# Optimization experiments

Measured on AMD Instinct MI355X. Metric: run time of the kernel, lower is better.

The kernel has to match this reference:

```python
import jax, jax.numpy as jnp
from jax import lax

D_MODEL = 2048
BATCH = 1
SEQ = 8192
DEPTH = 2

GRID_W = 64
CTX_LEN = 256
HEAD_DIM = 128
N_HEADS = D_MODEL // HEAD_DIM
NA_HEADS = N_HEADS // 2
NA_WIN_H = 8
NA_WIN_W = 16
SW_HEADS = N_HEADS - NA_HEADS
SW_KV_HEADS = 2
SW_RADIUS = 128
GQA_HEADS = N_HEADS
GQA_KV_HEADS = 4
BLOCK = 128
D_FF = ((8 * D_MODEL // 3 + 255) // 256) * 256
MACARON_WEIGHT = 0.5
ROPE_THETA = 10000.0
EPS = 1e-6
NEG_INF = -1e30
N_MOD = 9
N_EVEN = (DEPTH + 1) // 2
N_ODD = DEPTH // 2
AB_IN = (NA_HEADS + SW_HEADS + 2 * NA_HEADS + 2 * SW_KV_HEADS) * HEAD_DIM
C_IN = (GQA_HEADS + 2 * GQA_KV_HEADS) * HEAD_DIM
ATTN_SCALE = HEAD_DIM ** -0.5


def rms_norm(x, g):
    xf = x.astype(jnp.float32)
    y = xf * lax.rsqrt(jnp.mean(xf * xf, axis=-1, keepdims=True) + EPS)
    return (y * g.astype(jnp.float32)).astype(x.dtype)


def modulate(x, g, shift, scale):
    return rms_norm(x, g) * (1 + scale) + shift


def heads(t, n):
    return t.reshape(t.shape[:-1] + (n, HEAD_DIM))


def swiglu(h, w_gate, w_up, w_down):
    return (jax.nn.silu(h @ w_gate) * (h @ w_up)) @ w_down


def axial_rope_tables(n_tokens):
    t = jnp.arange(n_tokens)
    row = (t // GRID_W).astype(jnp.float32)
    col = (t % GRID_W).astype(jnp.float32)
    axis_dim = HEAD_DIM // 2
    inv = ROPE_THETA ** (-jnp.arange(0, axis_dim, 2, dtype=jnp.float32) / axis_dim)
    ang = jnp.concatenate([row[:, None] * inv, col[:, None] * inv], axis=-1)
    return jnp.cos(ang), jnp.sin(ang)


def apply_rope(x, cos, sin):
    x1, x2 = jnp.split(x.astype(jnp.float32), 2, axis=-1)
    c = cos[None, :, None, :]
    s = sin[None, :, None, :]
    return jnp.concatenate([x1 * c - x2 * s, x1 * s + x2 * c], axis=-1).astype(x.dtype)


def ctx_self_attention(q, k, v, sink=None):
    B, L, Hq, d = q.shape
    Hk = k.shape[2]
    G = Hq // Hk
    qg = q.reshape(B, L, Hk, G, d)
    s = jnp.einsum('blkgd,bmkd->bkglm', qg, k).astype(jnp.float32) * ATTN_SCALE
    if sink is not None:
        sk = jnp.broadcast_to(sink.reshape(Hk, G)[None, :, :, None, None].astype(jnp.float32), s.shape[:-1] + (1,))
        s = jnp.concatenate([s, sk], axis=-1)
    p = jax.nn.softmax(s, axis=-1)[..., :L].astype(v.dtype)
    o = jnp.einsum('bkglm,bmkd->blkgd', p, v)
    return o.reshape(B, L, Hq * d)


def neighbourhood_attention(q, k, v, kc, vc, rel_bias):
    B, S, H, d = q.shape
    rows = S // GRID_W
    wh = min(NA_WIN_H, rows)
    ww = NA_WIN_W
    n_win = wh * ww
    col = jnp.arange(GRID_W)
    cs = jnp.clip(col - ww // 2, 0, GRID_W - ww)
    col_idx = cs[:, None] + jnp.arange(ww)[None, :]
    dc = col_idx - col[:, None]

    def row_block(r):
        rs = jnp.clip(r - wh // 2, 0, rows - wh)
        row_idx = rs + jnp.arange(wh)
        dr = row_idx - r
        tok = (row_idx[None, :, None] * GRID_W + col_idx[:, None, :]).reshape(GRID_W, n_win)
        kw = jnp.take(k, tok, axis=1)
        vw = jnp.take(v, tok, axis=1)
        qr = lax.dynamic_slice_in_dim(q, r * GRID_W, GRID_W, axis=1)
        bias = rel_bias[:, dr[None, :, None] + NA_WIN_H - 1, dc[:, None, :] + NA_WIN_W - 1]
        bias = bias.reshape(H, GRID_W, n_win).astype(jnp.float32)
        s_win = jnp.einsum('bqhd,bqnhd->bhqn', qr, kw).astype(jnp.float32) * ATTN_SCALE + bias[None]
        s_ctx = jnp.einsum('bqhd,bmhd->bhqm', qr, kc).astype(jnp.float32) * ATTN_SCALE
        p = jax.nn.softmax(jnp.concatenate([s_win, s_ctx], axis=-1), axis=-1).astype(v.dtype)
        return (jnp.einsum('bhqn,bqnhd->bqhd', p[..., :n_win], vw)
                + jnp.einsum('bhqm,bmhd->bqhd', p[..., n_win:], vc))

    out = lax.map(row_block, jnp.arange(rows))
    return out.transpose(1, 0, 2, 3, 4).reshape(B, S, H * d)


def sliding_window_attention(q, k, v, kc, vc, sink):
    B, S, Hq, d = q.shape
    Hk = k.shape[2]
    G = Hq // Hk
    L = kc.shape[1]
    nb = S // BLOCK
    pad = ((0, 0), (BLOCK, BLOCK), (0, 0), (0, 0))

    def bands(t):
        tp = jnp.pad(t, pad).reshape(B, nb + 2, BLOCK, Hk, d)
        return jnp.concatenate([tp[:, :-2], tp[:, 1:-1], tp[:, 2:]], axis=2)

    kb = bands(k)
    vb = bands(v)
    qb = q.reshape(B, nb, BLOCK, Hk, G, d)
    s_win = jnp.einsum('bnikgd,bnjkd->bnkgij', qb, kb).astype(jnp.float32) * ATTN_SCALE
    i = jnp.arange(BLOCK)[:, None]
    j = jnp.arange(3 * BLOCK)[None, :]
    rel = j - BLOCK - i
    kpos = jnp.arange(nb)[:, None] * BLOCK - BLOCK + jnp.arange(3 * BLOCK)[None, :]
    valid = (jnp.abs(rel) <= SW_RADIUS)[None] & ((kpos >= 0) & (kpos < S))[:, None, :]
    s_win = jnp.where(valid[None, :, None, None], s_win, NEG_INF)
    s_ctx = jnp.einsum('bnikgd,bmkd->bnkgim', qb, kc).astype(jnp.float32) * ATTN_SCALE
    s_sink = jnp.broadcast_to(sink.reshape(Hk, G)[None, None, :, :, None, None].astype(jnp.float32),
                              s_win.shape[:-1] + (1,))
    p = jax.nn.softmax(jnp.concatenate([s_win, s_ctx, s_sink], axis=-1), axis=-1).astype(v.dtype)
    nw = 3 * BLOCK
    o = (jnp.einsum('bnkgij,bnjkd->bnikgd', p[..., :nw], vb)
         + jnp.einsum('bnkgim,bmkd->bnikgd', p[..., nw:nw + L], vc))
    return o.reshape(B, S, Hq * d)


def dense_block_attention(q, k, v, kc, vc):
    B, S, Hq, d = q.shape
    Hk = k.shape[2]
    G = Hq // Hk
    nb = S // BLOCK
    kk = jnp.concatenate([k, kc], axis=1)
    vv = jnp.concatenate([v, vc], axis=1)
    qb = q.reshape(B, nb, BLOCK, Hk, G, d).transpose(1, 0, 2, 3, 4, 5)

    def blk(qi):
        s = jnp.einsum('bikgd,bjkd->bkgij', qi, kk).astype(jnp.float32) * ATTN_SCALE
        p = jax.nn.softmax(s, axis=-1).astype(vv.dtype)
        return jnp.einsum('bkgij,bjkd->bikgd', p, vv)

    o = lax.map(blk, qb)
    return o.transpose(1, 0, 2, 3, 4, 5).reshape(B, S, Hq * d)


def mixer_na_sw(h, hc, w_in, w_out, na_qg, na_kg, rel_bias, sw_qg, sw_kg, sink, cos, sin, with_ctx):
    qa_d = NA_HEADS * HEAD_DIM
    q_d = qa_d + SW_HEADS * HEAD_DIM
    kva = NA_HEADS * HEAD_DIM
    kvb = SW_KV_HEADS * HEAD_DIM

    def q_split(p):
        qa = rms_norm(heads(p[..., :qa_d], NA_HEADS), na_qg)
        qb = rms_norm(heads(p[..., qa_d:], SW_HEADS), sw_qg)
        return qa, qb

    def kv_split(p):
        ka = rms_norm(heads(p[..., :kva], NA_HEADS), na_kg)
        va = heads(p[..., kva:2 * kva], NA_HEADS)
        kb = rms_norm(heads(p[..., 2 * kva:2 * kva + kvb], SW_KV_HEADS), sw_kg)
        vb = heads(p[..., 2 * kva + kvb:], SW_KV_HEADS)
        return ka, va, kb, vb

    p = h @ w_in
    qa, qb = q_split(p[..., :q_d])
    ka, va, kb, vb = kv_split(p[..., q_d:])
    qb = apply_rope(qb, cos, sin)
    kb = apply_rope(kb, cos, sin)
    ka_c, va_c, kb_c, vb_c = kv_split(hc @ w_in[:, q_d:])
    o_a = neighbourhood_attention(qa, ka, va, ka_c, va_c, rel_bias)
    o_b = sliding_window_attention(qb, kb, vb, kb_c, vb_c, sink)
    out = jnp.concatenate([o_a, o_b], axis=-1) @ w_out
    out_c = None
    if with_ctx:
        qa_c, qb_c = q_split(hc @ w_in[:, :q_d])
        out_c = jnp.concatenate([ctx_self_attention(qa_c, ka_c, va_c),
                                 ctx_self_attention(qb_c, kb_c, vb_c, sink)], axis=-1) @ w_out
    return out, out_c


def mixer_gqa(h, hc, w_in, w_out, q_gain, k_gain, cos, sin, with_ctx):
    qd = GQA_HEADS * HEAD_DIM
    kd = GQA_KV_HEADS * HEAD_DIM
    p = h @ w_in
    q = apply_rope(rms_norm(heads(p[..., :qd], GQA_HEADS), q_gain), cos, sin)
    k = apply_rope(rms_norm(heads(p[..., qd:qd + kd], GQA_KV_HEADS), k_gain), cos, sin)
    v = heads(p[..., qd + kd:], GQA_KV_HEADS)
    pc = hc @ w_in[:, qd:]
    kc = rms_norm(heads(pc[..., :kd], GQA_KV_HEADS), k_gain)
    vc = heads(pc[..., kd:], GQA_KV_HEADS)
    out = dense_block_attention(q, k, v, kc, vc) @ w_out
    out_c = None
    if with_ctx:
        qc = rms_norm(heads(hc @ w_in[:, :qd], GQA_HEADS), q_gain)
        out_c = ctx_self_attention(qc, kc, vc) @ w_out
    return out, out_c


def setup_inputs(seed: int = 0) -> dict:
    key = jax.random.key(seed)
    ks = jax.random.split(key, 24)
    f32 = jnp.float32
    nrm = lambda k, shape, s: jax.random.normal(k, shape, f32) * s
    gain = lambda k, shape: 1.0 + 0.02 * jax.random.normal(k, shape, f32)
    return {
        'x': nrm(ks[0], (BATCH, SEQ, D_MODEL), 1.0),
        'c': nrm(ks[1], (BATCH, D_MODEL), 1.0),
        'ctx': nrm(ks[2], (BATCH, CTX_LEN, D_MODEL), 1.0),
        'c_ctx': nrm(ks[3], (D_MODEL,), 1.0),
        'adaln_w': nrm(ks[4], (DEPTH, D_MODEL, N_MOD * D_MODEL), 0.5 * D_MODEL ** -0.5),
        'adaln_b': nrm(ks[5], (DEPTH, N_MOD * D_MODEL), 0.02),
        'norm_g': gain(ks[6], (DEPTH, 3, D_MODEL)),
        'ffn_w_gate': nrm(ks[7], (DEPTH, 2, D_MODEL, D_FF), D_MODEL ** -0.5),
        'ffn_w_up': nrm(ks[8], (DEPTH, 2, D_MODEL, D_FF), D_MODEL ** -0.5),
        'ffn_w_down': nrm(ks[9], (DEPTH, 2, D_FF, D_MODEL), D_FF ** -0.5),
        'ab_w_in': nrm(ks[10], (N_EVEN, D_MODEL, AB_IN), D_MODEL ** -0.5),
        'ab_w_out': nrm(ks[11], (N_EVEN, N_HEADS * HEAD_DIM, D_MODEL), (N_HEADS * HEAD_DIM) ** -0.5),
        'na_q_gain': gain(ks[12], (N_EVEN, HEAD_DIM)),
        'na_k_gain': gain(ks[13], (N_EVEN, HEAD_DIM)),
        'na_rel_bias': nrm(ks[14], (N_EVEN, NA_HEADS, 2 * NA_WIN_H - 1, 2 * NA_WIN_W - 1), 0.1),
        'sw_q_gain': gain(ks[15], (N_EVEN, HEAD_DIM)),
        'sw_k_gain': gain(ks[16], (N_EVEN, HEAD_DIM)),
        'sw_sink': nrm(ks[17], (N_EVEN, SW_HEADS), 0.5),
        'gqa_w_in': nrm(ks[18], (N_ODD, D_MODEL, C_IN), D_MODEL ** -0.5),
        'gqa_w_out': nrm(ks[19], (N_ODD, GQA_HEADS * HEAD_DIM, D_MODEL), (GQA_HEADS * HEAD_DIM) ** -0.5),
        'gqa_q_gain': gain(ks[20], (N_ODD, HEAD_DIM)),
        'gqa_k_gain': gain(ks[21], (N_ODD, HEAD_DIM)),
    }


def reference(x, c, ctx, c_ctx, adaln_w, adaln_b, norm_g, ffn_w_gate, ffn_w_up, ffn_w_down,
              ab_w_in, ab_w_out, na_q_gain, na_k_gain, na_rel_bias, sw_q_gain, sw_k_gain, sw_sink,
              gqa_w_in, gqa_w_out, gqa_q_gain, gqa_k_gain):
    S = x.shape[1]
    cos, sin = axial_rope_tables(S)
    xc = ctx
    for i in range(DEPTH):
        with_ctx = i < DEPTH - 1
        m = [t[:, None, :] for t in jnp.split(jax.nn.silu(c) @ adaln_w[i] + adaln_b[i], N_MOD, axis=-1)]
        mc = jnp.split(jax.nn.silu(c_ctx) @ adaln_w[i] + adaln_b[i], N_MOD, axis=-1)
        wa = (ffn_w_gate[i, 0], ffn_w_up[i, 0], ffn_w_down[i, 0])
        x = x + MACARON_WEIGHT * m[2] * swiglu(modulate(x, norm_g[i, 0], m[0], m[1]), *wa)
        xc = xc + MACARON_WEIGHT * mc[2] * swiglu(modulate(xc, norm_g[i, 0], mc[0], mc[1]), *wa)
# ... rest of the reference not shown
```

## Files before the change

### kernel.hip

```cpp
#include <hip/hip_runtime.h>
#include <hip/hip_cooperative_groups.h>
#include <cstdio>
#include <cstdint>
namespace cg = cooperative_groups;

#ifndef REPMASK
#define REPMASK 0
#endif
#ifndef MK_MULTI
#define MK_MULTI 0
#endif

constexpr int SEQ = 8192, CTXL = 256, MT = SEQ + CTXL, DM = 2048, FF = 5632, NMODV = 9 * DM;
constexpr int AB_IN = 4608, C_IN = 3072, GRIDW = 64;
constexpr float EPS = 1e-6f;
constexpr int NPHASE = 21;
constexpr int NSPLIT_DOWN = 22, NT_SPLIT_DOWN = 4;
constexpr int NSPLIT_OUT = 16, NT_SPLIT_OUT = 2;

constexpr size_t MiB = 1u << 20;
constexpr size_t WS_MOD = 0;
constexpr size_t WS_BAR = 512 * 1024, BAR_BYTES = 16384;
constexpr size_t WS_XC = 1 * MiB;
constexpr size_t WS_PART = 4 * MiB;
constexpr size_t WS_H = 52 * MiB;
constexpr size_t WS_O = 88 * MiB;
constexpr size_t WS_P = 124 * MiB;
constexpr size_t WS_A = 200 * MiB;
constexpr size_t WS_WGU = 292 * MiB;
constexpr size_t WS_WD = 468 * MiB;
constexpr size_t WS_WABIN = 556 * MiB;
constexpr size_t WS_WABOUT = 574 * MiB;
constexpr size_t WS_WGIN = 582 * MiB;
constexpr size_t WS_WGOUT = 594 * MiB;
constexpr size_t WS_END = 602 * MiB;
constexpr size_t WGU_ELEMS = (size_t)2 * FF * DM, WD_ELEMS = (size_t)DM * FF;

constexpr int LDS_BYTES = 143360;
constexpr int XCH_OFF = 131072;
constexpr int MISC_OFF = 141312;

typedef unsigned short bf16_t;
typedef short bf16x8 __attribute__((ext_vector_type(8)));
typedef short s16x4 __attribute__((ext_vector_type(4)));
typedef float f32x4 __attribute__((ext_vector_type(4)));
typedef float f32x2 __attribute__((ext_vector_type(2)));
typedef float f32x16 __attribute__((ext_vector_type(16)));
typedef unsigned u32x4 __attribute__((ext_vector_type(4)));
typedef unsigned u32x2 __attribute__((ext_vector_type(2)));
#define LAS __attribute__((address_space(3)))

__device__ __forceinline__ unsigned cvt_pk_bf16(float lo, float hi) { unsigned r; asm volatile("v_cvt_pk_bf16_f32 %0, %1, %2" : "=v"(r) : "v"(lo), "v"(hi)); return r; }
__device__ __forceinline__ int TID() { int t = threadIdx.x; asm volatile("" : "+v"(t)); return t; }
__device__ __forceinline__ int BID() { int b = blockIdx.x; asm volatile("" : "+s"(b)); return b; }
__device__ __forceinline__ float bf2f(unsigned short b) { return __uint_as_float(((unsigned)b) << 16); }
__device__ __forceinline__ float wave_sum(float v) {
#pragma unroll
    for (int o = 1; o < 64; o <<= 1) v += __shfl_xor(v, o);
    return v;
}

namespace pg8 {
constexpr int BM = 256, BK = 64, HALF = 128, HTB = HALF * BK * 2, STAGE_BYTES = 8 * HTB, NXCD = 8, WGM = 8;
__host__ __device__ __forceinline__ int lds_byte(int r, int c) { const int st = (r >> 4) * 2 + (c >> 5), rr = r & 15, cc = c & 31, ob = rr * 64 + cc * 2; return st * 1024 + (ob ^ (((ob >> 9) & 1) << 5)); }
__host__ __device__ __forceinline__ void stage_rc(int b, int& R, int& C) { const int st = b / 1024, sb = b % 1024, swz = sb ^ (((sb >> 9) & 1) << 5); R = (st >> 1) * 16 + swz / 64; C = (st & 1) * 32 + (swz % 64) / 2; }
__host__ __device__ __forceinline__ int perm32(int rho) { const int n = rho >> 4, i = rho & 15; return 8 * (i >> 2) + 4 * n + (i & 3); }

__host__ __device__ __forceinline__ int permrope(int s) { return 64 * ((s >> 4) & 1) + 16 * (s >> 5) + (s & 15); }
struct Unit { int pm, pn, k0, nt, split; };
struct Gemm { const bf16_t* A; const bf16_t* Bt; int K; };

struct Sched {
    int nM, nN, nwg, G, c, nt_full, nsplit_units, split_nt, split_pm;
    __device__ __forceinline__ void init(int nM_, int nN_, int K, int G_, int c_, int nsplit, int snt, int spm) {
        nM = nM_; nN = nN_; nwg = nM * nN; G = G_; c = c_; nt_full = K / BK; nsplit_units = nsplit * nN_; split_nt = snt; split_pm = spm; }
    __device__ __forceinline__ bool next(int i, Unit& u) const {
        const long L = (long)i * G + c;
        const bool reg = L < nwg; const int s = reg ? 0 : (int)(L - nwg);
        if (!reg && s >= nsplit_units) return false;
        int wgid = reg ? (int)L : 0; { const int q = nwg / NXCD, r = nwg % NXCD, xcd = wgid % NXCD, off = wgid / NXCD; wgid = (xcd < r ? xcd * (q + 1) : r * (q + 1) + (xcd - r) * q) + off; }
        const int nig = WGM * nN, gid = wgid / nig, fm = gid * WGM, gsz = (nM - fm) < WGM ? (nM - fm) : WGM;
        const int pm_r = fm + ((wgid % nig) % gsz), pn_r = (wgid % nig) / gsz;
        const int pn_s = s % nN, sp_s = s / nN;
        u.pm = __builtin_amdgcn_readfirstlane(reg ? pm_r : split_pm); u.pn = __builtin_amdgcn_readfirstlane(reg ? pn_r : pn_s);
        u.split = __builtin_amdgcn_readfirstlane(reg ? -1 : sp_s); u.k0 = __builtin_amdgcn_readfirstlane(reg ? 0 : sp_s * split_nt); u.nt = __builtin_amdgcn_readfirstlane(reg ? nt_full : split_nt);
        return true;
    }
};

__device__ __forceinline__ float silu_mul(float g, float u) { const float e = __builtin_amdgcn_exp2f(-g * 1.4426950408889634f); return g * __builtin_amdgcn_rcpf(1.0f + e) * u; }
struct EpiSwiGLU {
    static constexpr int PERM = 1;
    bf16_t* O; int ldc;
    __device__ __forceinline__ void operator()(const f32x4 (&acc)[2][2][4][2], const Unit& u, int wr, int wc, int fr, int fq) const {
        asm volatile("" : "+v"(fr), "+v"(fq));
        const int row0 = u.pm * BM + wr * 64 + fr; const int col0 = u.pn * HALF + wc * 32 + 8 * fq;
#pragma unroll
        for (int ai = 0; ai < 2; ++ai)
#pragma unroll
// ... 369 lines not shown

template <int MODE, int SDEPTH>
__device__ __forceinline__ void attn_unit(const UnitP& u, char* lds) {
  const int tid = TID(), wid = tid >> 6, lane = tid & 63, r32 = lane & 31, hi = lane >> 5;
  bf16_t* V_lds = (bf16_t*)lds; bf16_t* K_lds = (bf16_t*)(lds + 2 * SHM_V);
  float* ws = (float*)(lds + 2 * SHM_V + 2 * SHM_K) + wid * 64; float* li_l = ws; float* al_l = ws + 32;
  const float* biasL = (const float*)(lds + BIAS_OFF);
  const bf16_t* __restrict__ Kh = u.K; const bf16_t* __restrict__ Vh = u.V; const int LDK = u.ldk;
  float m_reg = -1e30f, l_reg = 0; f32x16 o[4] = {}; bf16x8 qr[8];
  const bf16_t* Qw = u.Q + (long)(wid * QBLK + r32) * u.ldq + hi * 8;
#pragma unroll
  for (int d0 = 0; d0 < 8; ++d0) qr[d0] = *reinterpret_cast<const bf16x8*>(Qw + d0 * 16);
  const int vb0 = (int)(uintptr_t)V_lds + v_rd_base(lane);
  struct { bf16x8 vs0, vs1, ks0, ks1; } sr_[SDEPTH];
#define SLOAD(i, k0) do { int t_ = tid; if (MODE != DENSE) asm volatile("" : "+v"(t_)); const int sr = t_ >> 4, sc = (t_ & 15) * 8; \
    const long _r0 = (long)((k0) + sr) * LDK + sc, _r1 = (long)((k0) + 32 + sr) * LDK + sc; \
    sr_[i].vs0 = *reinterpret_cast<const bf16x8*>(&Vh[_r0]); sr_[i].vs1 = *reinterpret_cast<const bf16x8*>(&Vh[_r1]); \
    sr_[i].ks0 = *reinterpret_cast<const bf16x8*>(&Kh[_r0]); sr_[i].ks1 = *reinterpret_cast<const bf16x8*>(&Kh[_r1]); } while (0)
#define SWRITE(b, i) do { int t_ = tid; if (MODE != DENSE) asm volatile("" : "+v"(t_)); const int sr = t_ >> 4, sc = (t_ & 15) * 8, vst0 = v_st(sr, sc), vst1 = v_st(32 + sr, sc); \
    *(bf16x8*)((char*)V_lds + (b) * SHM_V + vst0) = sr_[i].vs0;          \
    *(bf16x8*)((char*)V_lds + (b) * SHM_V + vst1) = sr_[i].vs1; int kc = sc * 2;               \
    *(bf16x8*)((char*)K_lds + (b) * SHM_K + KSWZ(sr, kc)) = sr_[i].ks0;                       \
    *(bf16x8*)((char*)K_lds + (b) * SHM_K + KSWZ(32 + sr, kc)) = sr_[i].ks1; } while (0)
#define SWAIT() do { if constexpr (SDEPTH == 2) asm volatile("s_waitcnt vmcnt(4)" ::: "memory"); else asm volatile("s_waitcnt vmcnt(0)" ::: "memory"); } while (0)
#define RESC(a) do { if (__any((a) < 1.f)) { if (hi == 0) al_l[r32] = (a); asm volatile("s_waitcnt lgkmcnt(0)" ::: "memory"); \
    _Pragma("unroll") for (int d = 0; d < 4; ++d) _Pragma("unroll") for (int r = 0; r < 16; ++r) o[d][r] *= al_l[crow(r, hi)]; } } while (0)
#define ROW0(t) tile_row0<MODE>(u, (t))
  f32x16 pA0, pA1, pB0, pB1; float mnA, mnB, alA, alB; bf16x8 pa0, pa1, pa2, pa3; const int NT = u.NT;
  constexpr int SE = 0, SO = SDEPTH - 1;
  SLOAD(SE, ROW0(0)); asm volatile("s_waitcnt vmcnt(0)" ::: "memory"); SWRITE(0, SE); __syncthreads();
  qkt(pA0, pA1, K_lds, qr, r32, hi); mask_tile<MODE>(pA0, pA1, u, 0, wid, r32, hi, biasL); partialSM(pA0, pA1, m_reg, mnA, alA);
  SLOAD(SO, ROW0(1)); if constexpr (SDEPTH == 2) { if (2 < NT) SLOAD(SE, ROW0(2)); }
  SWAIT(); SWRITE(1, SO); __syncthreads();
  for (int j = 1; j + 1 < NT; j += 2) {
    SBAR(); qkt(pB0, pB1, (bf16_t*)((char*)K_lds + SHM_K), qr, r32, hi);
    finishSM(pA0, pA1, alA, l_reg, pa0, pa1, pa2, pa3); SBAR();
    SLOAD(SO, ROW0(j + SDEPTH)); SBAR();
    pv_d0(o, vb0, pa0, pa1, pa2, pa3); mask_tile<MODE>(pB0, pB1, u, j, wid, r32, hi, biasL); partialSM(pB0, pB1, m_reg, mnB, alB);
    __syncthreads(); SWAIT(); SWRITE(0, SE);
    RESC(alB); __syncthreads();
    SBAR(); qkt(pA0, pA1, K_lds, qr, r32, hi);
    finishSM(pB0, pB1, alB, l_reg, pa0, pa1, pa2, pa3); SBAR();
    if (SDEPTH == 1 || j + 3 < NT) SLOAD(SE, ROW0(j + 1 + SDEPTH)); SBAR();
    pv_d0(o, vb0 + (int)SHM_V, pa0, pa1, pa2, pa3); mask_tile<MODE>(pA0, pA1, u, j + 1, wid, r32, hi, biasL); partialSM(pA0, pA1, m_reg, mnA, alA);
    __syncthreads(); SWAIT(); SWRITE(1, SO);
    RESC(alA); __syncthreads();
  }
  SBAR(); qkt(pB0, pB1, (bf16_t*)((char*)K_lds + SHM_K), qr, r32, hi);
  finishSM(pA0, pA1, alA, l_reg, pa0, pa1, pa2, pa3); SBAR();
  pv_d0(o, vb0, pa0, pa1, pa2, pa3); mask_tile<MODE>(pB0, pB1, u, NT - 1, wid, r32, hi, biasL); partialSM(pB0, pB1, m_reg, mnB, alB);
  __syncthreads(); RESC(alB);
  finishSM(pB0, pB1, alB, l_reg, pa0, pa1, pa2, pa3); SBAR();
  pv_d0(o, vb0 + (int)SHM_V, pa0, pa1, pa2, pa3);
  l_reg += __builtin_amdgcn_exp2f(u.sink_l2e - m_reg * (SCALE * 1.4426950408889634f));
  if (hi == 0) li_l[r32] = l_reg; asm volatile("s_waitcnt lgkmcnt(0)" ::: "memory");
  float rli[16];
#pragma unroll
  for (int r = 0; r < 16; ++r) rli[r] = __builtin_amdgcn_rcpf(li_l[crow(r, hi)]);
  bf16_t* Ow = u.O + (long)(wid * QBLK) * u.ldo;
#pragma unroll
  for (int r = 0; r < 16; ++r) { int orow = crow(r, hi);
#pragma unroll
    for (int d0 = 0; d0 < 4; ++d0) { const float v = o[d0][r] * rli[r]; Ow[(long)orow * u.ldo + d0 * 32 + r32] = (bf16_t)(cvt_pk_bf16(v, v) & 0xffffu); } }
  __syncthreads();
#undef SLOAD
#undef SWRITE
#undef SWAIT
#undef RESC
#undef ROW0
}
#undef KSWZ
#undef SBAR
}

struct Args { const float* in[22]; float* out; unsigned char* ws; int ph_lo, ph_hi; };
#define CAS __attribute__((address_space(4)))
__device__ __forceinline__ const float* INP(int i) { const CAS char* k = (const CAS char*)__builtin_amdgcn_kernarg_segment_ptr(); asm volatile("" : "+s"(k)); return *(const float* const CAS*)(k + 8 * i); }
__device__ __forceinline__ float* OUTP() { const CAS char* k = (const CAS char*)__builtin_amdgcn_kernarg_segment_ptr(); asm volatile("" : "+s"(k)); return *(float* const CAS*)(k + 8 * 22); }
__device__ __forceinline__ unsigned char* WSP() { const CAS char* k = (const CAS char*)__builtin_amdgcn_kernarg_segment_ptr(); asm volatile("" : "+s"(k)); return *(unsigned char* const CAS*)(k + 8 * 23); }
enum { I_X = 0, I_C, I_CTX, I_CCTX, I_ADAW, I_ADAB, I_NORMG, I_WG, I_WU, I_WD, I_ABIN, I_ABOUT, I_NAQG, I_NAKG, I_NABIAS, I_SWQG, I_SWKG, I_SINK, I_GIN, I_GOUT, I_GQG, I_GKG };

__device__ __forceinline__ unsigned f2bf(float f) { unsigned u = __builtin_bit_cast(unsigned, f); return (u + 0x7fffu + ((u >> 16) & 1u)) >> 16; }
__device__ __forceinline__ unsigned pk2(float lo, float hi) { return f2bf(lo) | (f2bf(hi) << 16); }
__device__ __forceinline__ void transpose_item(const float* __restrict__ W, int K, int N, bf16_t* WT, int mode, LAS float* scr, int item, int lane) {
    const int nblk = N / 32, kb = item / nblk, nb = item % nblk, k0 = 64 * kb, n0 = 32 * nb;
#pragma unroll 8
    for (int i = 0; i < 32; ++i) { const int kk = 2 * i + (lane >> 5); scr[kk * 33 + (lane & 31)] = W[(size_t)(k0 + kk) * N + n0 + (lane & 31)]; }
    asm volatile("s_waitcnt lgkmcnt(0)" ::: "memory");
    const int c = lane & 7;
    const int rbase = (mode == 0) ? n0 : ((n0 >> 7) * 256 + (n0 & 127) + (mode == 2 ? 128 : 0));
#pragma unroll
    for (int j = 0; j < 4; ++j) { const int n = (lane >> 3) + 8 * j; const LAS float* s = scr + (8 * c) * 33 + n;
        u32x4 o; o.x = pk2(s[0 * 33], s[1 * 33]); o.y = pk2(s[2 * 33], s[3 * 33]); o.z = pk2(s[4 * 33], s[5 * 33]); o.w = pk2(s[6 * 33], s[7 * 33]);
        *(u32x4*)(WT + (size_t)(rbase + n) * K + k0 + 8 * c) = o; }
    asm volatile("s_waitcnt lgkmcnt(0)" ::: "memory");
}
__device__ __forceinline__ void phase0(const Args& a, unsigned char* lds_g, int G) {
    const int tid = TID(), lane = tid & 63, wave = tid >> 6; const int bid = BID();
    float* sc = (float*)lds_g;
    float* red = sc + 4096;
    for (int i = tid; i < DM; i += 512) { const float c = INP(I_C)[i]; sc[i] = c / (1.0f + __expf(-c)); const float cc = INP(I_CCTX)[i]; sc[DM + i] = cc / (1.0f + __expf(-cc)); }
    __syncthreads();
    float* mod = (float*)(WSP() + WS_MOD);
    for (int unit = bid; unit < 256; unit += G) {
        const int layer = unit >> 7, col0 = (unit & 127) * 144;
        f32x4 a1 = {0.f, 0.f, 0.f, 0.f}, a2 = {0.f, 0.f, 0.f, 0.f};
        if (lane < 36) {
            const float* W = INP(I_ADAW) + (size_t)layer * DM * NMODV + col0 + 4 * lane;
            for (int k = wave * 256; k < wave * 256 + 256; k += 8) {
                f32x4 w[8];
#pragma unroll
                for (int q = 0; q < 8; ++q) w[q] = __builtin_nontemporal_load((const f32x4*)(W + (size_t)(k + q) * NMODV));
#pragma unroll
                for (int q = 0; q < 8; ++q) { a1 += w[q] * sc[k + q]; a2 += w[q] * sc[DM + k + q]; }
            }
#pragma unroll
            for (int e = 0; e < 4; ++e) { red[(wave * 2 + 0) * 144 + 4 * lane + e] = a1[e]; red[(wave * 2 + 1) * 144 + 4 * lane + e] = a2[e]; }
        }
        __syncthreads();
        if (tid < 288) { const int v = tid / 144, j = tid % 144; float s = INP(I_ADAB)[layer * NMODV + col0 + j];
#pragma unroll
            for (int w = 0; w < 8; ++w) s += red[(w * 2 + v) * 144 + j];
            mod[(size_t)(layer * 2 + v) * NMODV + col0 + j] = s; }
        __syncthreads();
    }
    LAS float* scr = (LAS float*)((LAS unsigned char*)lds_g + wave * 16384);
    const int gw = bid * 8 + wave, NGW = G * 8;
    constexpr int I_GU1 = (DM / 64) * (FF / 32);
    constexpr int I_D1 = (FF / 64) * (DM / 32);
    constexpr int I_GU = 8 * I_GU1, I_D = 4 * I_D1, I_ABI = (DM / 64) * (AB_IN / 32), I_SQ = (DM / 64) * (DM / 32), I_GI = (DM / 64) * (C_IN / 32);
    constexpr int NITEMS = I_GU + I_D + I_ABI + I_SQ + I_GI + I_SQ;
    bf16_t* wgu = (bf16_t*)(WSP() + WS_WGU); bf16_t* wd = (bf16_t*)(WSP() + WS_WD);
    for (int it = gw; it < NITEMS; it += NGW) {
        int r = it;
        if (r < I_GU) { const int q = r / I_GU1, lf = q >> 1, gu = q & 1; r -= q * I_GU1;
            transpose_item((gu ? INP(I_WU) : INP(I_WG)) + (size_t)lf * DM * FF, DM, FF, wgu + (size_t)lf * WGU_ELEMS, 1 + gu, scr, r, lane); continue; }
        r -= I_GU;
        if (r < I_D) { const int lf = r / I_D1; r -= lf * I_D1; transpose_item(INP(I_WD) + (size_t)lf * FF * DM, FF, DM, wd + (size_t)lf * WD_ELEMS, 0, scr, r, lane); continue; }
        r -= I_D;
        if (r < I_ABI) { transpose_item(INP(I_ABIN), DM, AB_IN, (bf16_t*)(WSP() + WS_WABIN), 0, scr, r, lane); continue; }
        r -= I_ABI;
        if (r < I_SQ) { transpose_item(INP(I_ABOUT), DM, DM, (bf16_t*)(WSP() + WS_WABOUT), 0, scr, r, lane); continue; }
        r -= I_SQ;
        if (r < I_GI) { transpose_item(INP(I_GIN), DM, C_IN, (bf16_t*)(WSP() + WS_WGIN), 0, scr, r, lane); continue; }
        r -= I_GI;
        transpose_item(INP(I_GOUT), DM, DM, (bf16_t*)(WSP() + WS_WGOUT), 0, scr, r, lane);
    }
}

__device__ __forceinline__ void modulate_phase(const float* xsrc, const float* csrc, float* cdst, const float* part, int nsplit, const float* cgate, float ccoef,
                                               const float* g, const float* shift_l, const float* scale_l, const float* shift_c, const float* scale_c, bf16_t* h, int nrows, int G, unsigned char* lds_g) {
    const int tid = TID(), lane = tid & 63, wave = tid >> 6;
    const int bid = BID();
    if (nrows > SEQ) {
        float* red = (float*)lds_g;
        float* ssl = red + 8 * DM;
        for (int r = bid; r < CTXL; r += G) {
            f32x4 s[8];
#pragma unroll
            for (int j = 0; j < 8; ++j) s[j] = (f32x4){0.f, 0.f, 0.f, 0.f};
            for (int sp = wave; sp < nsplit; sp += 8) { const f32x4* pr = (const f32x4*)(part + ((size_t)sp * 256 + r) * DM) + lane;
#pragma unroll
                for (int j = 0; j < 8; ++j) s[j] += pr[64 * j]; }
#pragma unroll
            for (int j = 0; j < 8; ++j) *((f32x4*)(red + wave * DM) + lane + 64 * j) = s[j];
            __syncthreads();
            const int col = wave * 256 + 4 * lane;
            f32x4 t = *(const f32x4*)(red + col);
#pragma unroll
            for (int w = 1; w < 8; ++w) t += *(const f32x4*)(red + w * DM + col);
            f32x4 v = *(const f32x4*)(csrc + (size_t)r * DM + col);
            if (nsplit > 0) v += ccoef * (*(const f32x4*)(cgate + col)) * t;
            *(f32x4*)(cdst + (size_t)r * DM + col) = v;
            const float ssw = wave_sum((v.x * v.x + v.y * v.y) + (v.z * v.z + v.w * v.w));
            if (lane == 0) ssl[wave] = ssw;
            __syncthreads();
            float ss = 0.f;
#pragma unroll
            for (int w = 0; w < 8; ++w) ss += ssl[w];
            const float rstd = 1.0f / sqrtf(ss * (1.0f / DM) + EPS);
            const f32x4 y = (v * rstd) * (*(const f32x4*)(g + col)); const f32x4 z = y * (*(const f32x4*)(scale_c + col) + 1.0f) + *(const f32x4*)(shift_c + col);
            u32x2 w2; w2.x = cvt_pk_bf16(z.x, z.y); w2.y = cvt_pk_bf16(z.z, z.w); *(u32x2*)(h + (size_t)(SEQ + r) * DM + col) = w2;
            __syncthreads();
        }
    }
    const int gw = bid * 8 + wave, NGW = G * 8;
    for (int row = gw; row < SEQ; row += NGW) {
        f32x4 v[8];
        const f32x4* xr = (const f32x4*)(xsrc + (size_t)row * DM) + lane;
#pragma unroll
        for (int j = 0; j < 8; ++j) v[j] = xr[64 * j];
        float ss = 0.f;
#pragma unroll
        for (int j = 0; j < 8; ++j) ss += (v[j].x * v[j].x + v[j].y * v[j].y) + (v[j].z * v[j].z + v[j].w * v[j].w);
        const float rstd = 1.0f / sqrtf(wave_sum(ss) * (1.0f / DM) + EPS);
        const f32x4* sh = (const f32x4*)shift_l + lane; const f32x4* scl = (const f32x4*)scale_l + lane;
        const f32x4* gg = (const f32x4*)g + lane;
        u32x2* ho = (u32x2*)(h + (size_t)row * DM) + lane;
#pragma unroll
        for (int j = 0; j < 8; ++j) { const f32x4 y = (v[j] * rstd) * gg[64 * j]; const f32x4 z = y * (scl[64 * j] + 1.0f) + sh[64 * j];
            u32x2 w; w.x = cvt_pk_bf16(z.x, z.y); w.y = cvt_pk_bf16(z.z, z.w); ho[64 * j] = w; }
    }
}

__device__ __forceinline__ void attn_phase0(const Args& a, unsigned char* lds_g, int G) {
    bf16_t* P = (bf16_t*)(WSP() + WS_P); bf16_t* O = (bf16_t*)(WSP() + WS_O);
    float* biasL = (float*)(lds_g + att::BIAS_OFF);
    const int tid0 = TID();
    for (int un = BID(); un < 528; un += G) {
        att::UnitP u; u.ldq = AB_IN; u.ldk = AB_IN; u.ldo = DM; u.sink_l2e = -INFINITY;
        if (un < 256) {
            const int h = un & 7, qb = un >> 3;
            for (int i = tid0; i < 465; i += 512) biasL[i] = INP(I_NABIAS)[h * 465 + i] * att::INV_SCALE;
            __syncthreads();
            u.Q = P + (size_t)(256 * qb) * AB_IN + h * 128; u.K = P + (16 + h) * 128; u.V = P + (24 + h) * 128; u.O = O + (size_t)(256 * qb) * DM + h * 128;
            u.NT = 16; u.base_row = 0; u.qb = qb;
            att::attn_unit<att::NA, 1>(u, (char*)lds_g);
        } else if (un < 512) {
            const int hq = (un - 256) & 7, qb = (un - 256) >> 3, kvh = hq >> 2;
            u.Q = P + (size_t)(256 * qb) * AB_IN + (8 + hq) * 128; u.K = P + (32 + kvh) * 128; u.V = P + (34 + kvh) * 128; u.O = O + (size_t)(256 * qb) * DM + (8 + hq) * 128;
            u.NT = 12; u.base_row = 0; u.qb = qb; u.sink_l2e = INP(I_SINK)[hq] * 1.4426950408889634f;
            att::attn_unit<att::SW, 1>(u, (char*)lds_g);
        } else {
            const int hh = un - 512;
            u.Q = P + (size_t)SEQ * AB_IN + hh * 128; u.O = O + (size_t)SEQ * DM + hh * 128;
            const bool nah = hh < 8; const int hq = nah ? 0 : hh - 8, kvh = hq >> 2;
            const int kslot = nah ? 16 + hh : 32 + kvh, vslot = nah ? 24 + hh : 34 + kvh;
            u.K = P + kslot * 128; u.V = P + vslot * 128;
            const float sk = INP(I_SINK)[hq] * 1.4426950408889634f; u.sink_l2e = nah ? -INFINITY : sk;
            u.NT = 4; u.base_row = SEQ; u.qb = 0;
// ... 34 lines not shown
    XcdBarrier b; b.bar = bar; b.x = xb_xcc_id(); b.st = st;
    if (threadIdx.x == 0) (void)xb_add(&bar[XB_XCNT(b.x)], 1u);
    return b;
}
__device__ __forceinline__ void xcd_barrier_complete(unsigned* bar, unsigned x, unsigned& nloc, unsigned& nx) {
    const unsigned G = gridDim.x * gridDim.y * gridDim.z;
    unsigned sum, cnt, mine, sp = 0u;
    for (;;) {
        sum = 0u; cnt = 0u; mine = 0u;
#pragma unroll
        for (unsigned j = 0; j < 16; ++j) { const unsigned c = xb_ld(&bar[XB_XCNT(j)]); sum += c; cnt += (c > 0u) ? 1u : 0u; mine = (j == x) ? c : mine; }
        if (sum == G) break;
        __builtin_amdgcn_s_sleep(1);
        if ((++sp & 255u) == 0u) { if (xb_ld(&bar[XB_TMO])) break; if (sp > XB_SPIN_CAP) { atomicAdd(&bar[XB_TMO], 1u); break; } }
    }
    nloc = mine > 0u ? mine : 1u; nx = cnt > 0u ? cnt : 1u;
}
__device__ __forceinline__ void xcd_barrier(const XcdBarrier& b) {
    asm volatile("s_waitcnt vmcnt(0)" ::: "memory");
    __syncthreads();
    if (threadIdx.x == 0) {
        unsigned* bar = b.bar;
        __builtin_amdgcn_s_waitcnt(0);
        unsigned nloc = b.st[0], nx = b.st[1];
        if (nloc == 0u) { xcd_barrier_complete(bar, b.x, nloc, nx); b.st[0] = nloc; b.st[1] = nx; }
        const unsigned old = xb_add(&bar[XB_XSUB(b.x)], 1u);
        const unsigned gen = old / nloc;
        if (old + 1u == (gen + 1u) * nloc) {
            __builtin_amdgcn_fence(__ATOMIC_RELEASE, "agent");
            asm volatile("s_waitcnt vmcnt(0)" ::: "memory");
            const unsigned og = xb_add(&bar[XB_TOP], 1u);
            const unsigned tg = og / nx;
            if (og + 1u == (tg + 1u) * nx) xb_add(&bar[XB_TOPGEN], 1u);
            else XB_SPIN(xb_ld(&bar[XB_TOPGEN]) == tg, bar);
            __builtin_amdgcn_fence(__ATOMIC_ACQUIRE, "agent");
            xb_add(&bar[XB_XGEN(b.x)], 1u);
            asm volatile("s_waitcnt vmcnt(0)" ::: "memory");
        } else {
            XB_SPIN(xb_ld(&bar[XB_XGEN(b.x)]) == gen, bar);
            __builtin_amdgcn_fence(__ATOMIC_ACQUIRE, "agent");
            asm volatile("s_waitcnt vmcnt(0)" ::: "memory");
        }
    }
    __syncthreads();
}

__global__ void __launch_bounds__(512, 2) mk_fwd(Args a) {
    extern __shared__ __attribute__((aligned(16))) unsigned char lds[];
    cg::grid_group grid = cg::this_grid();
    const int G = gridDim.x;
    LAS unsigned char* lds3 = (LAS unsigned char*)lds;
    volatile LAS unsigned* misc = (volatile LAS unsigned*)(lds3 + MISC_OFF);
    if (threadIdx.x < 2) misc[threadIdx.x] = 0u;
    __syncthreads();
    XcdBarrier bar = xcd_barrier_post((unsigned*)(WSP() + WS_BAR), misc);
    float* mod = (float*)(WSP() + WS_MOD);
    float* xc = (float*)(WSP() + WS_XC); float* part = (float*)(WSP() + WS_PART);
    bf16_t* H = (bf16_t*)(WSP() + WS_H); bf16_t* O = (bf16_t*)(WSP() + WS_O); bf16_t* P = (bf16_t*)(WSP() + WS_P); bf16_t* A = (bf16_t*)(WSP() + WS_A);
    for (int ph = a.ph_lo; ph < a.ph_hi; ++ph) {
        if (ph == 0) { phase0(a, lds, G); if (REPMASK & 1) { __syncthreads(); phase0(a, lds, G); } }
        else {
            const int layer = (ph - 1) / 10, sub = (ph - 1) % 10;
            const float* mL = mod + (size_t)(layer * 2 + 0) * NMODV; const float* mC = mod + (size_t)(layer * 2 + 1) * NMODV;
            const bool with_ctx = layer == 0;
            if (sub == 0 || sub == 3 || sub == 7) {
                const int k = sub == 0 ? 0 : (sub == 3 ? 1 : 2);
                const bool first = (ph == 1);
                const float* xsrc = (ph <= 3) ? INP(I_X) : OUTP();
                const float* csrc = first ? INP(I_CTX) : xc;
                const bool upd_prev = (sub == 0 && layer == 1);
                const int nsplit = (upd_prev || sub == 3) ? NSPLIT_DOWN : ((sub == 7) ? NSPLIT_OUT : 0);
                const float* cgate = upd_prev ? (mod + (size_t)(0 * 2 + 1) * NMODV + 8 * DM) : (sub == 3 ? mC + 2 * DM : mC + 5 * DM);
                const float ccoef = (sub == 7) ? 1.0f : 0.5f;
                const int nrows = (sub == 7 && !with_ctx) ? SEQ : MT;
                modulate_phase(xsrc, csrc, xc, part, nsplit, cgate, ccoef, INP(I_NORMG) + (size_t)(layer * 3 + k) * DM,
                               mL + (3 * k) * DM, mL + (3 * k + 1) * DM, mC + (3 * k) * DM, mC + (3 * k + 1) * DM, H, nrows, G, lds);
            } else if (sub == 1 || sub == 8) {
                const int f = sub == 1 ? 0 : 1; const int nM = (f == 1 && !with_ctx) ? SEQ / 256 : MT / 256;
                pg8::Gemm g{H, (const bf16_t*)(WSP() + WS_WGU) + (size_t)(layer * 2 + f) * WGU_ELEMS, DM};
                pg8::Sched S; S.init(nM, 2 * FF / 256, DM, G, BID(), 0, 0, 0);
                pg8::EpiSwiGLU E{A, FF};
                pg8::gemm_phase<pg8::EpiSwiGLU, true, true>(lds3, g, S, E);
                if (REPMASK & 2) pg8::gemm_phase<pg8::EpiSwiGLU, true, true>(lds3, g, S, E);
            } else if (sub == 2 || sub == 9) {
                const int f = sub == 2 ? 0 : 1; const bool ctxrows = !(f == 1 && !with_ctx);
                pg8::Gemm g{A, (const bf16_t*)(WSP() + WS_WD) + (size_t)(layer * 2 + f) * WD_ELEMS, FF};
                pg8::Sched S; S.init(SEQ / 256, DM / 256, FF, G, BID(), ctxrows ? NSPLIT_DOWN : 0, NT_SPLIT_DOWN, SEQ / 256);
                pg8::EpiResid E{(ph == 3) ? INP(I_X) : (const float*)OUTP(), OUTP(), mL + (f == 0 ? 2 : 8) * DM, 0.5f, part};
                pg8::gemm_phase<pg8::EpiResid, true, true>(lds3, g, S, E);
                if (REPMASK & 256) { pg8::EpiResid E2{(const float*)P, (float*)P, mL + (f == 0 ? 2 : 8) * DM, 0.5f, part}; pg8::gemm_phase<pg8::EpiResid, true, true>(lds3, g, S, E2); }
            } else if (sub == 4) {
                const int N = layer == 0 ? AB_IN : C_IN;
                pg8::Gemm g{H, (const bf16_t*)(WSP() + (layer == 0 ? WS_WABIN : WS_WGIN)), DM};
                pg8::Sched S; S.init(MT / 256, N / 256, DM, G, BID(), 0, 0, 0);
                pg8::EpiQK E{P, N, layer, layer == 0 ? INP(I_NAQG) : INP(I_GQG), layer == 0 ? INP(I_SWQG) : INP(I_GKG), INP(I_NAKG), INP(I_SWKG), (LAS float*)(lds3 + XCH_OFF)};
                pg8::gemm_phase<pg8::EpiQK, true, true>(lds3, g, S, E);
                if (REPMASK & 16) pg8::gemm_phase<pg8::EpiQK, true, true>(lds3, g, S, E);
            }
            else if (sub == 5) { if (layer == 0) { attn_phase0(a, lds, G); if (REPMASK & 32) attn_phase0(a, lds, G); } else { attn_phase1(a, lds, G); if (REPMASK & 4) attn_phase1(a, lds, G); } }
            else if (sub == 6) {
                pg8::Gemm g{O, (const bf16_t*)(WSP() + (layer == 0 ? WS_WABOUT : WS_WGOUT)), DM};
                pg8::Sched S; S.init(SEQ / 256, DM / 256, DM, G, BID(), with_ctx ? NSPLIT_OUT : 0, NT_SPLIT_OUT, SEQ / 256);
                pg8::EpiResid E{OUTP(), OUTP(), mL + 5 * DM, 1.0f, part};
                pg8::gemm_phase<pg8::EpiResid, true, true>(lds3, g, S, E);
                if (REPMASK & 512) { pg8::EpiResid E2{(const float*)A, (float*)A, mL + 5 * DM, 1.0f, part}; pg8::gemm_phase<pg8::EpiResid, true, true>(lds3, g, S, E2); }
            }
        }
        if (ph + 1 < a.ph_hi) {
            if (a.ph_lo < 0) grid.sync(); else xcd_barrier(bar);
            if (REPMASK & 8) xcd_barrier(bar); }
    }
}

extern "C" void kernel_launch(void* const* d_in, const int* in_sizes, int n_in, void* d_out, int out_size, void* d_ws, size_t ws_size, hipStream_t stream) {
    static int grid = 0;
    if (grid == 0) {
        if (n_in != 22 || out_size != SEQ * DM || ws_size < WS_END) { fprintf(stderr, "kernel_launch: unexpected shapes (n_in %d out %d ws %zu)\n", n_in, out_size, ws_size); grid = -1; return; }
        int dev = 0, cus = 0, per_cu = 0;
        hipGetDevice(&dev); hipDeviceGetAttribute(&cus, hipDeviceAttributeMultiprocessorCount, dev);
        if (hipFuncSetAttribute((const void*)mk_fwd, hipFuncAttributeMaxDynamicSharedMemorySize, LDS_BYTES) != hipSuccess) { fprintf(stderr, "kernel_launch: hipFuncSetAttribute failed\n"); grid = -1; return; }
        if (hipOccupancyMaxActiveBlocksPerMultiprocessor(&per_cu, (const void*)mk_fwd, 512, LDS_BYTES) != hipSuccess || per_cu < 1) { fprintf(stderr, "kernel_launch: occupancy query gave %d\n", per_cu); per_cu = 1; }
        (void)hipGetLastError();
        grid = cus * per_cu;
        if (grid > 256) grid = 256;
    }
    if (grid < 0) return;
    if (hipMemsetAsync((char*)d_ws + WS_BAR, 0, BAR_BYTES, stream) != hipSuccess) { fprintf(stderr, "kernel_launch: memset failed\n"); return; }
    Args a{};
    for (int i = 0; i < 22; ++i) a.in[i] = (const float*)d_in[i];
    a.out = (float*)d_out; a.ws = (unsigned char*)d_ws;
#if MK_MULTI
    for (int p = 0; p < NPHASE; ++p) { a.ph_lo = p; a.ph_hi = p + 1; hipLaunchKernelGGL(mk_fwd, dim3(grid), dim3(512), LDS_BYTES, stream, a); }
#else
    a.ph_lo = 0; a.ph_hi = NPHASE;
    void* args[] = {&a};
    hipError_t e = hipLaunchCooperativeKernel((const void*)mk_fwd, dim3(grid), dim3(512), args, LDS_BYTES, stream);
    if (e != hipSuccess) fprintf(stderr, "cooperative launch failed: %s (grid %d)\n", hipGetErrorString(e), grid);
#endif
}
```

Measured before the change: 3.756 ms.

## Defer weight conversion into idle blocks of later GEMM phases

Phase 0 now converts only the weights needed by the first layer's early phases. Transposes and bf16 conversions of later-layer FFN and GQA weights are handed to blocks left idle by the tile schedule of later GEMM phases (SwiGLU and QKV projections). Fixed per-wave quotas are assigned, and a deeper register-buffered load variant is used for this side work. The aim is to shorten the serial phase 0 by hiding conversion behind GEMM tail imbalance. The risk is that side work extends those phases if the idle blocks are not truly idle, and correctness depends on the static ordering assumptions that the static_assert encodes.

```diff
diff --git a/kernel.hip b/kernel.hip
--- a/kernel.hip
+++ b/kernel.hip
@@ -15,6 +15,9 @@
 constexpr int AB_IN = 4608, C_IN = 3072, GRIDW = 64;
 constexpr float EPS = 1e-6f;
 constexpr int NPHASE = 21;
+constexpr int SIDE_Q = 8, SIDE_E0 = 84 * 8 * SIDE_Q, SIDE_E1 = SIDE_E0 + 174 * 8 * SIDE_Q, SIDE_E2 = SIDE_E1 + 84 * 8 * SIDE_Q, SIDE_E3 = SIDE_E2 + 84 * 8 * SIDE_Q, SIDE_E4 = SIDE_E3 + 116 * 8 * SIDE_Q;
+constexpr int SIDE_END = SIDE_E4 < 38912 ? SIDE_E4 : 38912;
+static_assert(SIDE_E2 >= 3 * 5632 && SIDE_E3 >= 3 * 5632 + 3072 + 2048, "FFN(1,0) must be converted by phase 9, gqa_in / gqa_out by phase 12");
 constexpr int NSPLIT_DOWN = 22, NT_SPLIT_DOWN = 4;
 constexpr int NSPLIT_OUT = 16, NT_SPLIT_OUT = 2;
 
@@ -550,10 +553,18 @@
 
 __device__ __forceinline__ unsigned f2bf(float f) { unsigned u = __builtin_bit_cast(unsigned, f); return (u + 0x7fffu + ((u >> 16) & 1u)) >> 16; }
 __device__ __forceinline__ unsigned pk2(float lo, float hi) { return f2bf(lo) | (f2bf(hi) << 16); }
-__device__ __forceinline__ void transpose_item(const float* __restrict__ W, int K, int N, bf16_t* WT, int mode, LAS float* scr, int item, int lane) {
+template <bool DEEP> __device__ __forceinline__ void transpose_item(const float* __restrict__ W, int K, int N, bf16_t* WT, int mode, LAS float* scr, int item, int lane) {
     const int nblk = N / 32, kb = item / nblk, nb = item % nblk, k0 = 64 * kb, n0 = 32 * nb;
+    if constexpr (DEEP) {
+        float t[32];
+#pragma unroll
+        for (int i = 0; i < 32; ++i) { const int kk = 2 * i + (lane >> 5); t[i] = W[(size_t)(k0 + kk) * N + n0 + (lane & 31)]; }
+#pragma unroll
+        for (int i = 0; i < 32; ++i) { const int kk = 2 * i + (lane >> 5); scr[kk * 33 + (lane & 31)] = t[i]; }
+    } else {
 #pragma unroll 8
     for (int i = 0; i < 32; ++i) { const int kk = 2 * i + (lane >> 5); scr[kk * 33 + (lane & 31)] = W[(size_t)(k0 + kk) * N + n0 + (lane & 31)]; }
+    }
     asm volatile("s_waitcnt lgkmcnt(0)" ::: "memory");
     const int c = lane & 7;
     const int rbase = (mode == 0) ? n0 : ((n0 >> 7) * 256 + (n0 & 127) + (mode == 2 ? 128 : 0));
@@ -562,6 +573,38 @@
         u32x4 o; o.x = pk2(s[0 * 33], s[1 * 33]); o.y = pk2(s[2 * 33], s[3 * 33]); o.z = pk2(s[4 * 33], s[5 * 33]); o.w = pk2(s[6 * 33], s[7 * 33]);
         *(u32x4*)(WT + (size_t)(rbase + n) * K + k0 + 8 * c) = o; }
     asm volatile("s_waitcnt lgkmcnt(0)" ::: "memory");
+}
+constexpr int CV_GU1 = (DM / 64) * (FF / 32), CV_D1 = (FF / 64) * (DM / 32);
+constexpr int CV_GU = 8 * CV_GU1, CV_D = 4 * CV_D1, CV_ABI = (DM / 64) * (AB_IN / 32), CV_SQ = (DM / 64) * (DM / 32), CV_GI = (DM / 64) * (C_IN / 32);
+constexpr int CV_NP0 = 4 * CV_GU1 + 2 * CV_D1 + CV_ABI + CV_SQ;
+constexpr int CV_NDEF = 3 * CV_GU1 + CV_GI + CV_SQ + 3 * CV_GU1;
+__device__ __forceinline__ int cv_p0_to_full(int p) {
+    if (p < 4 * CV_GU1) return p;
+    p -= 4 * CV_GU1; if (p < 2 * CV_D1) return CV_GU + p;
+    p -= 2 * CV_D1; if (p < CV_ABI) return CV_GU + CV_D + p;
+    p -= CV_ABI; return CV_GU + CV_D + CV_ABI + p;
+}
+__device__ __forceinline__ int cv_def_to_full(int d) {
+    if (d < 3 * CV_GU1) { const int sub = d / CV_GU1, r = d - sub * CV_GU1; return sub < 2 ? (2 * 2 + sub) * CV_GU1 + r : CV_GU + 2 * CV_D1 + r; }
+    d -= 3 * CV_GU1; if (d < CV_GI) return CV_GU + CV_D + CV_ABI + CV_SQ + d;
+    d -= CV_GI; if (d < CV_SQ) return CV_GU + CV_D + CV_ABI + CV_SQ + CV_GI + d;
+    d -= CV_SQ; { const int sub = d / CV_GU1, r = d - sub * CV_GU1; return sub < 2 ? (3 * 2 + sub) * CV_GU1 + r : CV_GU + 3 * CV_D1 + r; }
+}
+template <bool DEEP> __device__ __forceinline__ void convert_item(int it, LAS float* scr, int lane) {
+    bf16_t* wgu = (bf16_t*)(WSP() + WS_WGU); bf16_t* wd = (bf16_t*)(WSP() + WS_WD);
+    int r = it;
+    if (r < CV_GU) { const int q = r / CV_GU1, lf = q >> 1, gu = q & 1; r -= q * CV_GU1;
+        transpose_item<DEEP>((gu ? INP(I_WU) : INP(I_WG)) + (size_t)lf * DM * FF, DM, FF, wgu + (size_t)lf * WGU_ELEMS, 1 + gu, scr, r, lane); return; }
+    r -= CV_GU;
+    if (r < CV_D) { const int lf = r / CV_D1; r -= lf * CV_D1; transpose_item<DEEP>(INP(I_WD) + (size_t)lf * FF * DM, FF, DM, wd + (size_t)lf * WD_ELEMS, 0, scr, r, lane); return; }
+    r -= CV_D;
+    if (r < CV_ABI) { transpose_item<DEEP>(INP(I_ABIN), DM, AB_IN, (bf16_t*)(WSP() + WS_WABIN), 0, scr, r, lane); return; }
+    r -= CV_ABI;
+    if (r < CV_SQ) { transpose_item<DEEP>(INP(I_ABOUT), DM, DM, (bf16_t*)(WSP() + WS_WABOUT), 0, scr, r, lane); return; }
+    r -= CV_SQ;
+    if (r < CV_GI) { transpose_item<DEEP>(INP(I_GIN), DM, C_IN, (bf16_t*)(WSP() + WS_WGIN), 0, scr, r, lane); return; }
+    r -= CV_GI;
+    transpose_item<DEEP>(INP(I_GOUT), DM, DM, (bf16_t*)(WSP() + WS_WGOUT), 0, scr, r, lane);
 }
 __device__ __forceinline__ void phase0(const Args& a, unsigned char* lds_g, int G) {
     const int tid = TID(), lane = tid & 63, wave = tid >> 6; const int bid = BID();
@@ -594,26 +637,16 @@
     }
     LAS float* scr = (LAS float*)((LAS unsigned char*)lds_g + wave * 16384);
     const int gw = bid * 8 + wave, NGW = G * 8;
-    constexpr int I_GU1 = (DM / 64) * (FF / 32);
-    constexpr int I_D1 = (FF / 64) * (DM / 32);
-    constexpr int I_GU = 8 * I_GU1, I_D = 4 * I_D1, I_ABI = (DM / 64) * (AB_IN / 32), I_SQ = (DM / 64) * (DM / 32), I_GI = (DM / 64) * (C_IN / 32);
-    constexpr int NITEMS = I_GU + I_D + I_ABI + I_SQ + I_GI + I_SQ;
-    bf16_t* wgu = (bf16_t*)(WSP() + WS_WGU); bf16_t* wd = (bf16_t*)(WSP() + WS_WD);
-    for (int it = gw; it < NITEMS; it += NGW) {
-        int r = it;
-        if (r < I_GU) { const int q = r / I_GU1, lf = q >> 1, gu = q & 1; r -= q * I_GU1;
-            transpose_item((gu ? INP(I_WU) : INP(I_WG)) + (size_t)lf * DM * FF, DM, FF, wgu + (size_t)lf * WGU_ELEMS, 1 + gu, scr, r, lane); continue; }
-        r -= I_GU;
-        if (r < I_D) { const int lf = r / I_D1; r -= lf * I_D1; transpose_item(INP(I_WD) + (size_t)lf * FF * DM, FF, DM, wd + (size_t)lf * WD_ELEMS, 0, scr, r, lane); continue; }
-        r -= I_D;
-        if (r < I_ABI) { transpose_item(INP(I_ABIN), DM, AB_IN, (bf16_t*)(WSP() + WS_WABIN), 0, scr, r, lane); continue; }
-        r -= I_ABI;
-        if (r < I_SQ) { transpose_item(INP(I_ABOUT), DM, DM, (bf16_t*)(WSP() + WS_WABOUT), 0, scr, r, lane); continue; }
-        r -= I_SQ;
-        if (r < I_GI) { transpose_item(INP(I_GIN), DM, C_IN, (bf16_t*)(WSP() + WS_WGIN), 0, scr, r, lane); continue; }
-        r -= I_GI;
-        transpose_item(INP(I_GOUT), DM, DM, (bf16_t*)(WSP() + WS_WGOUT), 0, scr, r, lane);
-    }
+    for (int p = gw; p < CV_NP0; p += NGW) convert_item<false>(cv_p0_to_full(p), scr, lane);
+    for (int d = (G == 256 ? SIDE_END : 0) + gw; d < CV_NDEF; d += NGW) convert_item<false>(cv_def_to_full(d), scr, lane);
+}
+__device__ __forceinline__ void side_convert(unsigned char* lds_g, int idle_from, int quota, int base, int end) {
+    const int bid = BID();
+    if (bid < idle_from) return;
+    const int tid = TID(), lane = tid & 63, wave = tid >> 6;
+    LAS float* scr = (LAS float*)((LAS unsigned char*)lds_g + wave * 16384);
+    const int first = base + ((bid - idle_from) * 8 + wave) * quota;
+    for (int q = 0; q < quota; ++q) { const int d = first + q; if (d < end) convert_item<true>(cv_def_to_full(d), scr, lane); }
 }
 
 __device__ __forceinline__ void modulate_phase(const float* xsrc, const float* csrc, float* cdst, const float* part, int nsplit, const float* cgate, float ccoef,
@@ -814,6 +847,8 @@
                 pg8::EpiSwiGLU E{A, FF};
                 pg8::gemm_phase<pg8::EpiSwiGLU, true, true>(lds3, g, S, E);
                 if (REPMASK & 2) pg8::gemm_phase<pg8::EpiSwiGLU, true, true>(lds3, g, S, E);
+                if (nM == MT / 256) { const int idle = (nM * (2 * FF / 256)) % G;
+                    if (G == 256) { if (ph == 2) side_convert(lds, idle, SIDE_Q, 0, SIDE_E0); else if (ph == 9) side_convert(lds, idle, SIDE_Q, SIDE_E1, SIDE_E2); else if (ph == 12) side_convert(lds, idle, SIDE_Q, SIDE_E2, SIDE_E3 < SIDE_END ? SIDE_E3 : SIDE_END); } }
             } else if (sub == 2 || sub == 9) {
                 const int f = sub == 2 ? 0 : 1; const bool ctxrows = !(f == 1 && !with_ctx);
                 pg8::Gemm g{A, (const bf16_t*)(WSP() + WS_WD) + (size_t)(layer * 2 + f) * WD_ELEMS, FF};
@@ -828,6 +863,7 @@
                 pg8::EpiQK E{P, N, layer, layer == 0 ? INP(I_NAQG) : INP(I_GQG), layer == 0 ? INP(I_SWQG) : INP(I_GKG), INP(I_NAKG), INP(I_SWKG), (LAS float*)(lds3 + XCH_OFF)};
                 pg8::gemm_phase<pg8::EpiQK, true, true>(lds3, g, S, E);
                 if (REPMASK & 16) pg8::gemm_phase<pg8::EpiQK, true, true>(lds3, g, S, E);
+                if (G == 256) { if (layer == 0) side_convert(lds, ((MT / 256) * (AB_IN / 256)) % G, SIDE_Q, SIDE_E0, SIDE_E1); else side_convert(lds, ((MT / 256) * (C_IN / 256)) % G, SIDE_Q, SIDE_E3 < SIDE_END ? SIDE_E3 : SIDE_END, SIDE_END); }
             }
             else if (sub == 5) { if (layer == 0) { attn_phase0(a, lds, G); if (REPMASK & 32) attn_phase0(a, lds, G); } else { attn_phase1(a, lds, G); if (REPMASK & 4) attn_phase1(a, lds, G); } }
             else if (sub == 6) {
```

New measurement: 3.705 ms. No clear change (-1.4%).
